# Performance work log

Hardware: AMD Instinct MI355X
Metric: run time of the kernel (lower is better)

## Reference

```python
import math
import jax
import jax.numpy as jnp
from jax import lax

D_MODEL = 1024
BATCH = 8
SEQ = 4096
DEPTH = 2

GRID_W = 64
CTX_LEN = 256
EPS = 1e-6
W_LRU = 256
LRU_BLOCKS = 4
LRU_BLK = W_LRU // LRU_BLOCKS
CONV_W = 4
LRU_C = 8.0
W_S5 = 256
S5_H = 16
S5_G = W_S5 // S5_H
S5_P = 64
DA_HEADS = 4
DA_DH = 64
DA_DV = 2 * DA_DH
W_DA = DA_HEADS * DA_DV
MIX_W = W_LRU + W_S5 + W_DA
SIDE_W = W_LRU + W_S5 + 2 * W_DA
IN_W = 2 * SIDE_W
SPLIT4 = (W_LRU, W_LRU + W_S5, W_LRU + W_S5 + W_DA)
Q_BLOCK = 128
ROPE_BASE = 10000.0
ROPE_F = DA_DH // 4


F32 = jnp.float32


def rms_norm(x, g):
    xf = x.astype(F32)
    y = xf * lax.rsqrt(jnp.mean(xf * xf, axis=-1, keepdims=True) + EPS)
    return (y * g.astype(F32)).astype(x.dtype)


def centred_dwconv(u, w, b):
    left = CONV_W // 2
    y = lax.conv_general_dilated(u, w.astype(u.dtype)[:, None, :], window_strides=(1,),
                                 padding=[(left, CONV_W - 1 - left)],
                                 dimension_numbers=('NWC', 'WIO', 'NWC'),
                                 feature_group_count=u.shape[-1])
    return y + b.astype(u.dtype)


def real_linear_op(e1, e2):
    a1, b1 = e1
    a2, b2 = e2
    return a1 * a2, a2 * b1 + b2


def complex_linear_op(e1, e2):
    ar1, ai1, br1, bi1 = e1
    ar2, ai2, br2, bi2 = e2
    return (ar1 * ar2 - ai1 * ai2, ar1 * ai2 + ai1 * ar2,
            ar2 * br1 - ai2 * bi1 + br2, ar2 * bi1 + ai2 * br1 + bi2)


def real_scan(a, b, h0, reverse):
    if h0 is not None:
        idx = a.shape[1] - 1 if reverse else 0
        b = b.at[:, idx].add(a[:, idx] * h0)
    _, h = lax.associative_scan(real_linear_op, (a, b), reverse=reverse, axis=1)
    return h


def block_diag(xb, w):
    y = jnp.einsum('btnc,ncd->btnd', xb, w.astype(F32))
    return y.reshape(xb.shape[0], xb.shape[1], -1)


def rglru_scans(u, conv_w, conv_b, wa, ba, wx, bx, lam, h0):
    bsz, t, _ = u.shape
    xc = centred_dwconv(u, conv_w, conv_b).astype(F32)
    xb = xc.reshape(bsz, t, LRU_BLOCKS, LRU_BLK)
    hs = []
    for d in range(2):
        gate_r = jax.nn.sigmoid(block_diag(xb, wa[d]) + ba[d].astype(F32))
        gate_i = jax.nn.sigmoid(block_diag(xb, wx[d]) + bx[d].astype(F32))
        log_a = -LRU_C * gate_r * jax.nn.softplus(-lam[d].astype(F32))
        a = jnp.exp(log_a)
        b = jnp.sqrt(-jnp.expm1(2.0 * log_a)) * (gate_i * xc)
        hs.append(real_scan(a, b, None if h0 is None else h0[d], reverse=(d == 1)))
    return hs


def s5_discretise(lam_re, lam_im, log_dt, b_re, b_im):
    lam_re = lam_re.astype(F32)
    lam_im = lam_im.astype(F32)
    dt = jnp.exp(log_dt.astype(F32))[:, None]
    mag = jnp.exp(lam_re * dt)
    ang = lam_im * dt
    ab_re = mag * jnp.cos(ang)
    ab_im = mag * jnp.sin(ang)
    nr = ab_re - 1.0
    ni = ab_im
    den = lam_re * lam_re + lam_im * lam_im
    cf_re = ((nr * lam_re + ni * lam_im) / den)[..., None]
    cf_im = ((ni * lam_re - nr * lam_im) / den)[..., None]
    b_re = b_re.astype(F32)
    b_im = b_im.astype(F32)
    return ab_re, ab_im, cf_re * b_re - cf_im * b_im, cf_re * b_im + cf_im * b_re


def s5_scan(u, disc, h0, reverse):
    ab_re, ab_im, bb_re, bb_im = disc
    bsz, t, _ = u.shape
    ug = u.astype(F32).reshape(bsz, t, S5_G, S5_H)
    bu_re = jnp.einsum('btgh,gph->btgp', ug, bb_re)
    bu_im = jnp.einsum('btgh,gph->btgp', ug, bb_im)
    if h0 is not None:
        idx = t - 1 if reverse else 0
        h_re, h_im = h0
        bu_re = bu_re.at[:, idx].add(ab_re * h_re - ab_im * h_im)
        bu_im = bu_im.at[:, idx].add(ab_re * h_im + ab_im * h_re)
    a_re = jnp.broadcast_to(ab_re, bu_re.shape)
    a_im = jnp.broadcast_to(ab_im, bu_im.shape)
    _, _, s_re, s_im = lax.associative_scan(complex_linear_op, (a_re, a_im, bu_re, bu_im),
                                            reverse=reverse, axis=1)
    return s_re, s_im


def final_state(states, reverse):
    idx = 0 if reverse else -1
    return states[0][:, idx], states[1][:, idx]


def s5_output(u, states, c_re, c_im, d_skip, w_glu, b_glu):
    uf = u.astype(F32)
    bsz, t, _ = u.shape
    y = d_skip.astype(F32) * uf
    for d in range(2):
        s_re, s_im = states[d]
        r = (jnp.einsum('btgp,ghp->btgh', s_re, c_re[d].astype(F32))
             - jnp.einsum('btgp,ghp->btgh', s_im, c_im[d].astype(F32)))
        y = y + r.reshape(bsz, t, W_S5)
    z = jax.nn.gelu(y)
    return z * jax.nn.sigmoid(z @ w_glu.astype(F32) + b_glu.astype(F32))


def rot_half(x, ang):
    f = ang.shape[-1]
    cos = jnp.cos(ang).astype(x.dtype)[:, None, None, :]
    sin = jnp.sin(ang).astype(x.dtype)[:, None, None, :]
    x1, x2 = x[..., :f], x[..., f:]
    return jnp.concatenate([x1 * cos - x2 * sin, x2 * cos + x1 * sin], axis=-1)


def rope_axial(x, ang_row, ang_col):
    half = x.shape[-1] // 2
    return jnp.concatenate([rot_half(x[..., :half], ang_row), rot_half(x[..., half:], ang_col)], axis=-1)


def diff_softmax_attend(q, k, v, lam):
    s = jnp.einsum('bqhmd,bkhmd->bhmqk', q, k).astype(F32) * (DA_DH ** -0.5)
    p = jax.nn.softmax(s, axis=-1)
    w = p[:, :, 0] - lam * p[:, :, 1]
    return jnp.einsum('bhqk,bkhe->bqhe', w.astype(v.dtype), v)


def latent_diff_attention(q, k_all, v_all, lam):
    bsz, t = q.shape[:2]
    nb = t // Q_BLOCK
    qb = jnp.moveaxis(q.reshape(bsz, nb, Q_BLOCK, DA_HEADS, 2, DA_DH), 1, 0)
    ob = lax.map(lambda qq: diff_softmax_attend(qq, k_all, v_all, lam), qb)
    return jnp.moveaxis(ob, 0, 1).reshape(bsz, t, DA_HEADS, DA_DV)


def combine_branches(h_lru, s5_st, u_s5, o_att, g_lru, g_s5, g_att,
                     c_re, c_im, d_skip, w_glu, b_glu, da_g, lam_init, w_out):
    dtype = g_lru.dtype
    bsz, t, _ = g_lru.shape
    y_a = (h_lru[0] + h_lru[1]) * jax.nn.silu(g_lru.astype(F32))
    y_s = s5_output(u_s5, s5_st, c_re, c_im, d_skip, w_glu, b_glu) * jax.nn.silu(g_s5.astype(F32))
    o = rms_norm(o_att, da_g).astype(F32) * (1.0 - lam_init)
    y_d = o.reshape(bsz, t, W_DA) * jax.nn.silu(g_att.astype(F32))
    y = jnp.concatenate([y_a.astype(dtype), y_s.astype(dtype), y_d.astype(dtype)], axis=-1)
    return y @ w_out


def setup_inputs(seed: int = 0) -> dict:
    key = jax.random.key(seed)
    ks = iter(jax.random.split(key, 32))
    L, D = DEPTH, D_MODEL

    def nrm(shape, scale):
        return scale * jax.random.normal(next(ks), shape, F32)

    x = nrm((BATCH, SEQ, D), 1.0)
    c = nrm((BATCH, D), 1.0)
    ctx = nrm((BATCH, CTX_LEN, D), 1.0)
    c_ctx = nrm((D,), 1.0)
    norm_g = 1.0 + nrm((L, D), 0.02)
    w_mod = nrm((L, D, 3 * D), 0.5 * D ** -0.5)
    b_mod = nrm((L, 3 * D), 0.02)
    w_in = nrm((L, D, IN_W), D ** -0.5)
    w_out = nrm((L, MIX_W, D), MIX_W ** -0.5)
    lru_conv_w = nrm((L, CONV_W, W_LRU), CONV_W ** -0.5)
    lru_conv_b = nrm((L, W_LRU), 0.02)
    lru_wa = nrm((L, 2, LRU_BLOCKS, LRU_BLK, LRU_BLK), LRU_BLK ** -0.5)
    lru_ba = nrm((L, 2, W_LRU), 0.02)
    lru_wx = nrm((L, 2, LRU_BLOCKS, LRU_BLK, LRU_BLK), LRU_BLK ** -0.5)
    lru_bx = nrm((L, 2, W_LRU), 0.02)
    a_pow = jax.random.uniform(next(ks), (L, 2, W_LRU), F32, 0.9, 0.999)
    a0 = a_pow ** (1.0 / LRU_C)
    lru_lam = jnp.log(a0) - jnp.log1p(-a0)
    s5_lam_re = -0.5 + nrm((L, 2, S5_G, S5_P), 0.01)
    s5_lam_im = jnp.pi * jnp.arange(S5_P, dtype=F32) + nrm((L, 2, S5_G, S5_P), 0.01)
    s5_log_dt = jax.random.uniform(next(ks), (L, 2, S5_G), F32, math.log(1e-3), math.log(1e-1))
    s5_b_re = nrm((L, 2, S5_G, S5_P, S5_H), (2 * S5_H) ** -0.5)
    s5_b_im = nrm((L, 2, S5_G, S5_P, S5_H), (2 * S5_H) ** -0.5)
    s5_c_re = nrm((L, 2, S5_G, S5_H, S5_P), 0.5)
    s5_c_im = nrm((L, 2, S5_G, S5_H, S5_P), 0.5)
    s5_d = nrm((L, W_S5), 1.0)
    s5_w_glu = nrm((L, W_S5, W_S5), W_S5 ** -0.5)
    s5_b_glu = nrm((L, W_S5), 0.02)
    da_lam = nrm((L, 2, 2, DA_DH), 0.1)
    da_norm_g = 1.0 + nrm((L, DA_DV), 0.02)
    final_g = 1.0 + nrm((D,), 0.02)
    return {'x': x, 'c': c, 'ctx': ctx, 'c_ctx': c_ctx, 'norm_g': norm_g,
            'w_mod': w_mod, 'b_mod': b_mod, 'w_in': w_in, 'w_out': w_out,
            'lru_conv_w': lru_conv_w, 'lru_conv_b': lru_conv_b, 'lru_wa': lru_wa, 'lru_ba': lru_ba,
            'lru_wx': lru_wx, 'lru_bx': lru_bx, 'lru_lam': lru_lam,
            's5_lam_re': s5_lam_re, 's5_lam_im': s5_lam_im, 's5_log_dt': s5_log_dt,
            's5_b_re': s5_b_re, 's5_b_im': s5_b_im, 's5_c_re': s5_c_re, 's5_c_im': s5_c_im,
            's5_d': s5_d, 's5_w_glu': s5_w_glu, 's5_b_glu': s5_b_glu,
            'da_lam': da_lam, 'da_norm_g': da_norm_g, 'final_g': final_g}


def reference(x, c, ctx, c_ctx, norm_g, w_mod, b_mod, w_in, w_out,
              lru_conv_w, lru_conv_b, lru_wa, lru_ba, lru_wx, lru_bx, lru_lam,
              s5_lam_re, s5_lam_im, s5_log_dt, s5_b_re, s5_b_im, s5_c_re, s5_c_im,
              s5_d, s5_w_glu, s5_b_glu, da_lam, da_norm_g, final_g):
    bsz, t, _ = x.shape
    tc = ctx.shape[1]
    rows = t // GRID_W
    row_pos = jnp.broadcast_to(jnp.arange(rows, dtype=F32)[:, None], (rows, GRID_W)).reshape(t)
    col_pos = jnp.broadcast_to(jnp.arange(GRID_W, dtype=F32)[None, :], (rows, GRID_W)).reshape(t)
    inv_freq = jnp.exp(-math.log(ROPE_BASE) * jnp.arange(ROPE_F, dtype=F32) / ROPE_F)
    ang_row = row_pos[:, None] * inv_freq[None, :]
    ang_col = col_pos[:, None] * inv_freq[None, :]

    silu_c = jax.nn.silu(c)
    silu_cc = jax.nn.silu(c_ctx)
    h = x
    hc = ctx
    for l in range(DEPTH):
        last = l == DEPTH - 1
        shift, scale, gate = jnp.split(silu_c @ w_mod[l] + b_mod[l], 3, axis=-1)
        shift_c, scale_c, gate_c = jnp.split(silu_cc @ w_mod[l] + b_mod[l], 3, axis=-1)
        n_lat = rms_norm(h, norm_g[l]) * (1.0 + scale[:, None]) + shift[:, None]
        n_ctx = rms_norm(hc, norm_g[l]) * (1.0 + scale_c) + shift_c
        p_lat = n_lat @ w_in[l]
        p_ctx = n_ctx @ (w_in[l][:, :SIDE_W] if last else w_in[l])
        ua_l, us_l, k_l, v_l = jnp.split(p_lat[..., :SIDE_W], SPLIT4, axis=-1)
        ga_l, gs_l, q_l, gd_l = jnp.split(p_lat[..., SIDE_W:], SPLIT4, axis=-1)
        ua_c, us_c, k_c, v_c = jnp.split(p_ctx[..., :SIDE_W], SPLIT4, axis=-1)
# ... rest of the reference not shown
```

## Files before the change

kernel.hip:

```cpp
#include <hip/hip_runtime.h>
#include <hip/hip_bf16.h>
#include <hip/hip_cooperative_groups.h>
#include <cstdio>
#include <cstdint>
namespace cg = cooperative_groups;

#ifndef MULTI
#define MULTI 0
#endif
#ifndef PROBE_DUP
#define PROBE_DUP 0
#endif

#define DI __device__ __forceinline__
typedef unsigned short u16;
using bf16x8 = __attribute__((ext_vector_type(8))) short;
using s16x4  = __attribute__((ext_vector_type(4))) short;
using f32x4  = __attribute__((ext_vector_type(4))) float;
using f32x16 = __attribute__((ext_vector_type(16))) float;
using u32x4  = __attribute__((ext_vector_type(4))) unsigned;

constexpr int NB = 8, TL = 4096, DM = 1024, TC = 256, SEQ = TC + TL, ROWS = NB * SEQ;
constexpr int INW = 3072;
constexpr int C_UA = 0, C_US = 256, C_K = 512, C_V = 1024, C_GA = 1536, C_GS = 1792, C_Q = 2048, C_GD = 2560;
// ... 200 lines not shown
    LDA(At, 1, 1); BAR; WAIT_L(0); MMA(1, 0, At, B0); MMA(1, 1, At, B1); BAR; }
  if (wr == 0) BAR;
  int fr_ = fr, fq_ = fq, wr_ = wr, wc_ = wc;
  asm volatile("" : "+v"(fr_), "+v"(fq_), "+s"(wr_), "+s"(wc_));
#define fr fr_
#define fq fq_
#define wr wr_
#define wc wc_
  const int b = brow / SEQ, s0 = brow % SEQ;
  if (MODE == 0) {
    const bool lat = s0 >= TC;
#pragma unroll
    for (int ai = 0; ai < 2; ++ai)
#pragma unroll
      for (int bj = 0; bj < 2; ++bj) {
        const int colbase = bcol + bj * HALF + wc * 32;
        const bool isrope = lat && ((colbase >= C_K && colbase < C_V) || (colbase >= C_Q && colbase < C_GD));
#pragma unroll
        for (int m = 0; m < 4; ++m) {
          const int lr = ai * HALF + wr * 64 + m * 16 + fr;
          f32x4 x1 = acc[ai][bj][m][0], x2 = acc[ai][bj][m][1];
          if (isrope) {
            const int t = s0 + lr - TC; const int pos = (colbase & 32) ? (t & 63) : (t >> 6);
            const f32x4 cs = *reinterpret_cast<const f32x4*>(p.rope + pos * 16 + fq * 4), sn = *reinterpret_cast<const f32x4*>(p.rope + 1024 + pos * 16 + fq * 4);
            const f32x4 o1 = x1 * cs - x2 * sn, o2 = x2 * cs + x1 * sn; x1 = o1; x2 = o2;
          }
          u16* dst = p.pbuf + (size_t)(brow + lr) * INW + colbase + fq * 4;
          uint2 w1, w2; w1.x = cvtpk(x1[0] + 0.f, x1[1] + 0.f); w1.y = cvtpk(x1[2] + 0.f, x1[3] + 0.f); w2.x = cvtpk(x2[0] + 0.f, x2[1] + 0.f); w2.y = cvtpk(x2[2] + 0.f, x2[3] + 0.f);
          *reinterpret_cast<uint2*>(dst) = w1; *reinterpret_cast<uint2*>(dst + 16) = w2;
        }
      }
  } else {
    const bool isctx = s0 < TC;
    const float* gate = p.mod + (l * 9 + (isctx ? 8 : b)) * 3072 + 2048;
    const float* srcb = isctx ? ((l == 0) ? p.ctx : p.hc) : ((l == 0) ? p.x : p.out);
    float* dstb = isctx ? p.hc : p.out;
    const size_t rbase = isctx ? (size_t)b * TC : ((size_t)b * TL - TC);
#pragma unroll
    for (int ai = 0; ai < 2; ++ai)
#pragma unroll
      for (int bj = 0; bj < 2; ++bj)
#pragma unroll
        for (int n = 0; n < 2; ++n) {
          const int col = bcol + bj * HALF + wc * 32 + n * 16 + fq * 4;
          const f32x4 gt = *reinterpret_cast<const f32x4*>(gate + col);
#pragma unroll
          for (int m = 0; m < 4; ++m) {
            const int lr = ai * HALF + wr * 64 + m * 16 + fr; const int s = s0 + lr;
            const size_t off = (rbase + s) * 1024 + col;
            const f32x4 sv = *reinterpret_cast<const f32x4*>(srcb + off);
            *reinterpret_cast<f32x4*>(dstb + off) = sv + gt * acc[ai][bj][m][n];
          }
        }
  }
  __syncthreads();
#undef fr
#undef fq
#undef wr
#undef wc
#undef SA
#undef SB
#undef STAGE
#undef LDA
#undef LDB
#undef MMA
}

template <int MODE>
DI void gemm_phase(const int tix, const Params& p, int l, const u16* A, const u16* Bt, int nN, char* smem) {
  constexpr int nM = ROWS / BM;
  const int nwg = nM * nN; const bool last = (l == 1);
  for (int T = blockIdx.x; T < nwg; T += gridDim.x) {
    int wgid = T;
    { int q = nwg / NXCD, r = nwg % NXCD, xcd = wgid % NXCD, off = wgid / NXCD; wgid = (xcd < r ? xcd * (q + 1) : r * (q + 1) + (xcd - r) * q) + off; }
    int nig = WGM * nN, gid = wgid / nig, fm = gid * WGM, gsz = min(nM - fm, WGM);
    int pm = fm + ((wgid % nig) % gsz), pn = (wgid % nig) / gsz;
    const bool isctx = (pm % 17) == 0;
    if (last && isctx && (MODE == 1 || pn >= 6)) continue;
    gemm_tile<MODE>(tix, p, l, A, Bt, pm * BM, pn * BM, (u16*)smem);
  }
}
}

namespace at {
constexpr int NW = 8, QBLK = 32, KVBLK = 64;
constexpr float SCALE = 0.125f, THR = 8.f;
constexpr int LDQ = INW, LDK = INW, LDO = 1024;
constexpr int SHM_V = KVBLK * 128 * 2, SHM_K = KVBLK * 64 * 2;
#define KSWZ(row, colB) ((row) * 128 + ((colB) ^ (((row) & 7) << 4)))
#define SBAR() __builtin_amdgcn_sched_barrier(0)

DI void partialSM(f32x16& p0, f32x16& p1, float& m_reg, float& mn, float& alpha) {
  constexpr float C = SCALE * 1.4426950408889634f;
  float pmax = p0[0];
  for (int r = 1; r < 16; ++r) pmax = fmaxf(pmax, p0[r]);
  for (int r = 0; r < 16; ++r) pmax = fmaxf(pmax, p1[r]);
  { auto rr = __builtin_amdgcn_permlane32_swap(__float_as_uint(pmax), __float_as_uint(pmax), false, false);
    pmax = fmaxf(__uint_as_float(rr[0]), __uint_as_float(rr[1])); }
  if (__builtin_expect(__all(pmax - m_reg <= THR / SCALE), 1)) { mn = m_reg; alpha = 1.f; }
  else { mn = fmaxf(m_reg, pmax); alpha = __builtin_amdgcn_exp2f((m_reg - mn) * C); m_reg = mn; }
  float mnC = -mn * C;
  for (int r = 0; r < 16; ++r) p0[r] = fmaf(p0[r], C, mnC);
  for (int r = 0; r < 16; ++r) p1[r] = fmaf(p1[r], C, mnC);
  for (int r = 0; r < 16; ++r) p0[r] = __builtin_amdgcn_exp2f(p0[r]);
}
DI void finishSM(f32x16& p0, f32x16& p1, float alpha, float& l_reg, bf16x8& pa0, bf16x8& pa1, bf16x8& pa2, bf16x8& pa3) {
  for (int r = 0; r < 16; ++r) p1[r] = __builtin_amdgcn_exp2f(p1[r]);
  float ps = 0;
  for (int r = 0; r < 16; ++r) ps += p0[r];
  for (int r = 0; r < 16; ++r) ps += p1[r];
  { auto rr = __builtin_amdgcn_permlane32_swap(__float_as_uint(ps), __float_as_uint(ps), false, false);
    ps = __uint_as_float(rr[0]) + __uint_as_float(rr[1]); }
  l_reg = l_reg * alpha + ps;
#define PK4(P, BASE, OUT) do { unsigned a0 = cvtpk(P[BASE + 0], P[BASE + 1]), a1 = cvtpk(P[BASE + 2], P[BASE + 3]);   \
    unsigned b0 = cvtpk(P[BASE + 4], P[BASE + 5]), b1 = cvtpk(P[BASE + 6], P[BASE + 7]);                              \
    auto r0 = __builtin_amdgcn_permlane32_swap(a0, b0, false, false); auto r1 = __builtin_amdgcn_permlane32_swap(a1, b1, false, false); \
    u32x4 w = {r0[0], r1[0], r0[1], r1[1]}; OUT = *reinterpret_cast<bf16x8*>(&w); } while (0)
  PK4(p0, 0, pa0); PK4(p0, 8, pa1); PK4(p1, 0, pa2); PK4(p1, 8, pa3);
#undef PK4
}
DI void qkt(f32x16& p0, f32x16& p1, const char* Ks, const bf16x8* qr, int r32, int hi) {
  p0 = f32x16{}; p1 = f32x16{};
#pragma unroll
  for (int d0 = 0; d0 < 4; ++d0) { int cb = (d0 * 16 + hi * 8) * 2;
    bf16x8 b0 = *reinterpret_cast<const bf16x8*>(Ks + KSWZ(r32, cb));
    bf16x8 b1 = *reinterpret_cast<const bf16x8*>(Ks + KSWZ(32 + r32, cb));
    p0 = MFMA32(b0, qr[d0], p0);
    p1 = MFMA32(b1, qr[d0], p1); }
}
DI int v_st(int k, int c) { const int kk = (k & ~0xC) | ((k & 4) << 1) | ((k & 8) >> 1); return ((kk >> 3) * 4 + (c >> 5)) * 512 + ((kk & 7) * 32 + (c & 31)) * 2; }
DI int v_rd_base(int lane) { return ((lane & 3) << 3) | (((lane >> 2) & 3) << 6) | (((lane >> 4) & 1) << 5) | (((lane >> 5) & 1) << 8); }
constexpr int v_rd_off(int d0, int ks, int half) { return d0 * 512 + ks * 4096 + half * 2048; }
template <int OFF> DI s16x4 tr_read(int vb) {
  s16x4 r; asm volatile("ds_read_b64_tr_b16 %0, %1 offset:%2" : "=&v"(r) : "v"(vb), "i"(OFF) : "memory"); return r;
}
template <int D0> DI void pv_one(f32x16& od, int vb, bf16x8 pa0, bf16x8 pa1, bf16x8 pa2, bf16x8 pa3) {
  const s16x4 l0 = tr_read<v_rd_off(D0, 0, 0)>(vb), h0 = tr_read<v_rd_off(D0, 0, 1)>(vb), l1 = tr_read<v_rd_off(D0, 1, 0)>(vb), h1 = tr_read<v_rd_off(D0, 1, 1)>(vb);
  const s16x4 l2 = tr_read<v_rd_off(D0, 2, 0)>(vb), h2 = tr_read<v_rd_off(D0, 2, 1)>(vb), l3 = tr_read<v_rd_off(D0, 3, 0)>(vb), h3 = tr_read<v_rd_off(D0, 3, 1)>(vb);
  asm volatile("s_waitcnt lgkmcnt(0)" ::: "memory"); SBAR();
#define PK(L, H) (bf16x8){L[0], L[1], L[2], L[3], H[0], H[1], H[2], H[3]}
  od = MFMA32(pa0, PK(l0, h0), od);
  od = MFMA32(pa1, PK(l1, h1), od);
  od = MFMA32(pa2, PK(l2, h2), od);
  od = MFMA32(pa3, PK(l3, h3), od);
#undef PK
}
DI void pv_d0(f32x16* o, int vb, bf16x8 pa0, bf16x8 pa1, bf16x8 pa2, bf16x8 pa3) {
  pv_one<0>(o[0], vb, pa0, pa1, pa2, pa3); pv_one<1>(o[1], vb, pa0, pa1, pa2, pa3); pv_one<2>(o[2], vb, pa0, pa1, pa2, pa3); pv_one<3>(o[3], vb, pa0, pa1, pa2, pa3);
}

DI void attn_body(const int tix, const u16* __restrict__ Qb, const u16* __restrict__ Kh, const u16* __restrict__ Vh, u16* __restrict__ Ob, int seq, char* lds) {
  const int tid = tix, wid = tid >> 6, lane = tid & 63, r32 = lane & 31, hi = lane >> 5;
  char* V_lds = lds; char* K_lds = lds + 2 * SHM_V;
  float* ws = (float*)(lds + 2 * SHM_V + 2 * SHM_K) + wid * 64; float* li_l = ws; float* al_l = ws + 32;
  float m_reg = -1e30f, l_reg = 0; f32x16 o[4] = {}; bf16x8 qr[4];
  const u16* Qw = Qb + (long)(wid * QBLK + r32) * LDQ + hi * 8;
#pragma unroll
  for (int d0 = 0; d0 < 4; ++d0) qr[d0] = *reinterpret_cast<const bf16x8*>(Qw + d0 * 16);
  const int sr = tid >> 4, sc = (tid & 15) * 8, vst0 = v_st(sr, sc), vst1 = v_st(32 + sr, sc);
  const int ksr = tid >> 3, ksc = (tid & 7) * 8, kst = KSWZ(ksr, ksc * 2);
  const int vb0 = (int)(uintptr_t)V_lds + v_rd_base(lane);
  struct { bf16x8 vs0, vs1, ks0; } sr_[2];
#define SLOAD(i, k0) do { sr_[i].vs0 = *reinterpret_cast<const bf16x8*>(&Vh[(long)((k0) + sr) * LDK + sc]); sr_[i].vs1 = *reinterpret_cast<const bf16x8*>(&Vh[(long)((k0) + 32 + sr) * LDK + sc]); \
    sr_[i].ks0 = *reinterpret_cast<const bf16x8*>(&Kh[(long)((k0) + ksr) * LDK + ksc]); } while (0)
#define SWRITE(b, i) do { *(bf16x8*)(V_lds + (b) * SHM_V + vst0) = sr_[i].vs0;          \
    *(bf16x8*)(V_lds + (b) * SHM_V + vst1) = sr_[i].vs1;               \
// ... 179 lines not shown
  for (int st_ = 0; st_ < SEQ / 256; ++st_) {
    const int sg0 = st_ * 256 + wid * 32;
    const bf16x8 ua = uan;
    { const int sgn = (st_ + 1 < SEQ / 256) ? sg0 + 256 : sg0; uan = *reinterpret_cast<const bf16x8*>(ubase + (size_t)smap(sgn + r, dir) * INW); }
    f32x16 z16 = {};
    f32x16 sre[2], sim[2];
    sre[0] = MFMA32(ua, bb[0], z16); sre[1] = MFMA32(ua, bb[1], z16); sim[0] = MFMA32(ua, bb[2], z16); sim[1] = MFMA32(ua, bb[3], z16);
    float cinr[2][4], cini[2][4];
#pragma unroll
    for (int st = 0; st < 2; ++st) {
      const float a_r = ar[st][0], a_i = ai[st][0];
      float Er[4], Ei[4];
#pragma unroll
      for (int g4 = 0; g4 < 4; ++g4) {
#pragma unroll
        for (int j = 1; j < 4; ++j) {
          const float pr = sre[st][4 * g4 + j - 1], pi = sim[st][4 * g4 + j - 1];
          sre[st][4 * g4 + j] += a_r * pr - a_i * pi;
          sim[st][4 * g4 + j] += a_r * pi + a_i * pr;
        }
        Er[g4] = sre[st][4 * g4 + 3]; Ei[g4] = sim[st][4 * g4 + 3];
      }
      float c_r = 0.f, c_i = 0.f;
      const float a4r = ar[st][3], a4i = ai[st][3];
#pragma unroll
      for (int g4 = 0; g4 < 4; ++g4) {
        const float oEr = __shfl_xor(Er[g4], 32), oEi = __shfl_xor(Ei[g4], 32);
        const float E0r = h ? oEr : Er[g4], E0i = h ? oEi : Ei[g4], E1r = h ? Er[g4] : oEr, E1i = h ? Ei[g4] : oEi;
        const float c0r = c_r, c0i = c_i;
        float nr = a4r * c_r - a4i * c_i + E0r, ni = a4r * c_i + a4i * c_r + E0i; c_r = nr; c_i = ni;
        const float c1r = c_r, c1i = c_i;
        nr = a4r * c_r - a4i * c_i + E1r; ni = a4r * c_i + a4i * c_r + E1i; c_r = nr; c_i = ni;
        cinr[st][g4] = h ? c1r : c0r; cini[st][g4] = h ? c1i : c0i;
      }
      if (h == 0) { exch[(wid * 32 + r) * 4 + st * 2] = c_r; exch[(wid * 32 + r) * 4 + st * 2 + 1] = c_i; }
    }
    __syncthreads();
#pragma unroll
    for (int st = 0; st < 2; ++st) {
      float tr = scr[st], ti = sci[st], mr = tr, mi = ti;
#pragma unroll
      for (int j = 0; j < 8; ++j) {
        const float er = exch[(j * 32 + r) * 4 + st * 2], ei = exch[(j * 32 + r) * 4 + st * 2 + 1];
        if (j == wid) { mr = tr; mi = ti; }
        const float nr = a32r[st] * tr - a32i[st] * ti + er, ni = a32r[st] * ti + a32i[st] * tr + ei; tr = nr; ti = ni;
      }
      scr[st] = tr; sci[st] = ti;
      float qr = h ? (ar[st][3] * mr - ai[st][3] * mi) : mr, qi = h ? (ar[st][3] * mi + ai[st][3] * mr) : mi;
#pragma unroll
      for (int g4 = 0; g4 < 4; ++g4) {
        const float cr_ = cinr[st][g4] + qr, ci_ = cini[st][g4] + qi;
        { const float nq = a8r_[st] * qr - a8i_[st] * qi; qi = a8r_[st] * qi + a8i_[st] * qr; qr = nq; }
#pragma unroll
        for (int j = 0; j < 4; ++j) {
          const int i = 4 * g4 + j;
          const float vr = sre[st][i] + ar[st][j] * cr_ - ai[st][j] * ci_;
          const float vi = sim[st][i] + ar[st][j] * ci_ + ai[st][j] * cr_;
          const int m = crow(i, h);
          const unsigned w = cvtpk(vr, vi);
          Sl[m * 136 + st * 32 + r] = (u16)(w & 0xffffu);
          Sl[m * 136 + 64 + st * 32 + r] = (u16)(w >> 16);
        }
      }
    }
    WAVE_SYNC();
#pragma unroll
    for (int mt = 0; mt < 2; ++mt) {
      f32x4 y = {};
#pragma unroll
      for (int s = 0; s < 4; ++s) {
        const bf16x8 a = *reinterpret_cast<const bf16x8*>(Sl + (mt * 16 + c16) * 136 + 32 * s + 8 * kq);
        y = __builtin_amdgcn_mfma_f32_16x16x32_bf16(a, cf[s], y, 0, 0, 0);
      }
#pragma unroll
      for (int j = 0; j < 4; ++j) { const int s = smap(sg0 + mt * 16 + kq * 4 + j, dir); yout[(size_t)s * 256] = f2bf(y[j]); }
    }
    __syncthreads();
  }
}

DI void phase_mix(const int tix, const Params& p, int l, char* smem, int* s_item, int cbase = 0) {
  const int tid = tix, wid = __builtin_amdgcn_readfirstlane(tid >> 6);
#define NEXT_ITEM(cidx) if (tid == 0) *s_item = atomicAdd(&p.counters[l * 8 + cbase + (cidx)], 1); __syncthreads(); const int item = *s_item; __syncthreads();
  for (int rep = 0; rep < ((PROBE_DUP & 1) ? 2 : 1); ++rep)
  for (;;) { NEXT_ITEM(0 + 3 * rep); if (item >= 128) break; lru_wg_item(tix, p, l, item, smem); }
  for (int rep = 0; rep < ((PROBE_DUP & 2) ? 2 : 1); ++rep)
  for (;;) { NEXT_ITEM(1 + 3 * rep); if (item >= 256) break; s5_wg_item(tix, p, l, item, smem); }
  const int n_att = 1024 + (l == 0 ? 64 : 0);
  for (int rep = 0; rep < ((PROBE_DUP & 4) ? 2 : 1); ++rep)
  for (;;) {
    NEXT_ITEM(2 + 3 * rep); if (item >= n_att) break;
    int b, hm, q0, seq;
    if (item < 1024) { const int qb = item & 15; hm = (item >> 4) & 7; b = item >> 7; q0 = TC + qb * 256; seq = SEQ; }
    else { const int a = item - 1024; hm = a & 7; b = a >> 3; q0 = 0; seq = TC; }
    const u16* base = p.pbuf + (size_t)b * SEQ * INW;
    at::attn_body(tix, base + (size_t)q0 * INW + C_Q + hm * 64, base + C_K + hm * 64, base + C_V + (hm >> 1) * 128,
                  p.obuf + ((size_t)b * SEQ + q0) * 1024 + hm * 128, seq, smem);
  }
#undef NEXT_ITEM
}

DI void unpack8(const bf16x8 v, float* f) {
#pragma unroll
  for (int k = 0; k < 8; ++k) f[k] = bf2f((u16)v[k]);
}
DI bf16x8 pack8(const float* f) {
  u32x4 w = {cvtpk(f[0], f[1]), cvtpk(f[2], f[3]), cvtpk(f[4], f[5]), cvtpk(f[6], f[7])};
  return *reinterpret_cast<bf16x8*>(&w);
}
DI void phase_combine(const int tix, const Params& p, int l, char* smem) {
  const int tid = tix, wid = tid >> 6, lane = tid & 63, r = lane & 31, h = lane >> 5;
  float* zf = (float*)smem;
  u16* zb = (u16*)(smem + 32 * 260 * 4);
  const float lam = p.lamv[l], onem = 1.f - p.lamv[2 + l];
  bf16x8 wg[16];
  { const u16* wt = p.wgluT + (size_t)l * 65536 + (size_t)(wid * 32 + r) * 256 + 8 * h;
#pragma unroll
    for (int s = 0; s < 16; ++s) wg[s] = *reinterpret_cast<const bf16x8*>(wt + 16 * s); }
  const float bglu = p.s5_b_glu[l * 256 + wid * 32 + r];
  const size_t DSTRIDE = (size_t)ROWS * 256;
  for (int item = blockIdx.x; item < ROWS / 32; item += gridDim.x) {
    const int row0 = item * 32;
    if (l == 1 && (row0 % SEQ) < TC) continue;
#pragma unroll
    for (int i = 0; i < 2; ++i) {
      const int id = tid + NTHR * i, rr = id >> 5, c8 = (id & 31) * 8; const size_t row = row0 + rr;
      const u16* pr = p.pbuf + row * INW;
      float h0[8], h1[8], y0[8], y1[8], ga[8], us[8], o[8], z[8];
      unpack8(*reinterpret_cast<const bf16x8*>(p.hl + row * 256 + c8), h0);
      unpack8(*reinterpret_cast<const bf16x8*>(p.hl + DSTRIDE + row * 256 + c8), h1);
      unpack8(*reinterpret_cast<const bf16x8*>(p.ys + row * 256 + c8), y0);
      unpack8(*reinterpret_cast<const bf16x8*>(p.ys + DSTRIDE + row * 256 + c8), y1);
      unpack8(*reinterpret_cast<const bf16x8*>(pr + C_GA + c8), ga);
      unpack8(*reinterpret_cast<const bf16x8*>(pr + C_US + c8), us);
      const f32x4 d0 = *reinterpret_cast<const f32x4*>(p.s5_d + l * 256 + c8), d1 = *reinterpret_cast<const f32x4*>(p.s5_d + l * 256 + c8 + 4);
#pragma unroll
      for (int k = 0; k < 8; ++k) {
        o[k] = (h0[k] + h1[k]) * silu_f(ga[k]);
        z[k] = gelu_tanh((k < 4 ? d0[k] : d1[k - 4]) * us[k] + y0[k] + y1[k]);
      }
      *reinterpret_cast<bf16x8*>(p.nbuf + row * 1024 + c8) = pack8(o);
      *reinterpret_cast<f32x4*>(zf + rr * 260 + c8) = f32x4{z[0], z[1], z[2], z[3]};
      *reinterpret_cast<f32x4*>(zf + rr * 260 + c8 + 4) = f32x4{z[4], z[5], z[6], z[7]};
      *reinterpret_cast<bf16x8*>(zb + rr * 264 + c8) = pack8(z);
    }
    __syncthreads();
    f32x16 acc = {};
#pragma unroll
    for (int s = 0; s < 16; ++s) {
      const bf16x8 a = *reinterpret_cast<const bf16x8*>(zb + r * 264 + 16 * s + 8 * h);
      acc = MFMA32(a, wg[s], acc);
    }
#pragma unroll
    for (int i = 0; i < 16; ++i) {
      const int m = crow(i, h), col = wid * 32 + r;
      const float zz = zf[m * 260 + col];
      zf[m * 260 + col] = zz * sigmoid_f(acc[i] + bglu);
    }
    __syncthreads();
#pragma unroll
    for (int i = 0; i < 2; ++i) {
      const int id = tid + NTHR * i, rr = id >> 5, c8 = (id & 31) * 8; const size_t row = row0 + rr;
      float gs[8], o[8];
      unpack8(*reinterpret_cast<const bf16x8*>(p.pbuf + row * INW + C_GS + c8), gs);
      const f32x4 g0 = *reinterpret_cast<const f32x4*>(zf + rr * 260 + c8), g1 = *reinterpret_cast<const f32x4*>(zf + rr * 260 + c8 + 4);
#pragma unroll
      for (int k = 0; k < 8; ++k) o[k] = (k < 4 ? g0[k] : g1[k - 4]) * silu_f(gs[k]);
      *reinterpret_cast<bf16x8*>(p.nbuf + row * 1024 + 256 + c8) = pack8(o);
    }
#pragma unroll
    for (int it = 0; it < 4; ++it) {
      const int pair = (tid >> 4) + 32 * it, rr = pair >> 2, head = pair & 3, e8 = (tid & 15) * 8; const size_t row = row0 + rr;
      float o1[8], o2[8], gd[8], v[8], o[8];
      unpack8(*reinterpret_cast<const bf16x8*>(p.obuf + row * 1024 + head * 256 + e8), o1);
      unpack8(*reinterpret_cast<const bf16x8*>(p.obuf + row * 1024 + head * 256 + 128 + e8), o2);
      unpack8(*reinterpret_cast<const bf16x8*>(p.pbuf + row * INW + C_GD + head * 128 + e8), gd);
      const f32x4 n0 = *reinterpret_cast<const f32x4*>(p.da_norm_g + l * 128 + e8), n1 = *reinterpret_cast<const f32x4*>(p.da_norm_g + l * 128 + e8 + 4);
      float ss = 0.f;
#pragma unroll
      for (int k = 0; k < 8; ++k) { v[k] = o1[k] - lam * o2[k]; ss += v[k] * v[k]; }
      ss += __shfl_xor(ss, 1); ss += __shfl_xor(ss, 2); ss += __shfl_xor(ss, 4); ss += __shfl_xor(ss, 8);
// ... 39 lines not shown
DI unsigned xb_xcc_id() { return (unsigned)__builtin_amdgcn_s_getreg((3 << 11) | 20) & 0xFu; }
#define XB_SPIN(cond, bar) do { unsigned _sp = 0; while (cond) { __builtin_amdgcn_s_sleep(1); \
    if ((++_sp & 255u) == 0u) { if (xb_ld(&(bar)[XB_TMO])) break; if (_sp > XB_SPIN_CAP) { atomicAdd(&(bar)[XB_TMO], 1u); break; } } } } while (0)
struct XcdBarrier { unsigned* bar; unsigned x; volatile LAS unsigned* st; };
DI XcdBarrier xcd_barrier_post(int tid, unsigned* bar, volatile LAS unsigned* st) {
  XcdBarrier b; b.bar = bar; b.x = xb_xcc_id(); b.st = st;
  if (tid == 0) (void)xb_add(&bar[XB_XCNT(b.x)], 1u);
  return b;
}
DI void xcd_barrier_complete(unsigned* bar, unsigned x, unsigned& nloc, unsigned& nx) {
  const unsigned G = gridDim.x;
  unsigned sum, cnt, mine, sp = 0u;
  for (;;) {
    sum = 0u; cnt = 0u; mine = 0u;
#pragma unroll
    for (unsigned j = 0; j < 16; ++j) { const unsigned c = xb_ld(&bar[XB_XCNT(j)]); sum += c; cnt += (c > 0u) ? 1u : 0u; mine = (j == x) ? c : mine; }
    if (sum == G) break;
    __builtin_amdgcn_s_sleep(1);
    if ((++sp & 255u) == 0u) { if (xb_ld(&bar[XB_TMO])) break; if (sp > XB_SPIN_CAP) { atomicAdd(&bar[XB_TMO], 1u); break; } }
  }
  nloc = mine > 0u ? mine : 1u; nx = cnt > 0u ? cnt : 1u;
}
DI void xcd_barrier(int tid, const XcdBarrier& b) {
  asm volatile("s_waitcnt vmcnt(0)" ::: "memory");
  __syncthreads();
  if (tid == 0) {
    unsigned* bar = b.bar;
    __builtin_amdgcn_s_waitcnt(0);
    unsigned nloc = b.st[0], nx = b.st[1];
    if (nloc == 0u) { xcd_barrier_complete(bar, b.x, nloc, nx); b.st[0] = nloc; b.st[1] = nx; }
    const unsigned old = xb_add(&bar[XB_XSUB(b.x)], 1u);
    const unsigned gen = old / nloc;
    if (old + 1u == (gen + 1u) * nloc) {
      __builtin_amdgcn_fence(__ATOMIC_RELEASE, "agent");
      asm volatile("s_waitcnt vmcnt(0)" ::: "memory");
      const unsigned og = xb_add(&bar[XB_TOP], 1u);
      const unsigned tg = og / nx;
      if (og + 1u == (tg + 1u) * nx) xb_add(&bar[XB_TOPGEN], 1u);
      else XB_SPIN(xb_ld(&bar[XB_TOPGEN]) == tg, bar);
      __builtin_amdgcn_fence(__ATOMIC_ACQUIRE, "agent");
      xb_add(&bar[XB_XGEN(b.x)], 1u);
      asm volatile("s_waitcnt vmcnt(0)" ::: "memory");
    } else {
      XB_SPIN(xb_ld(&bar[XB_XGEN(b.x)]) == gen, bar);
      __builtin_amdgcn_fence(__ATOMIC_ACQUIRE, "agent");
      asm volatile("s_waitcnt vmcnt(0)" ::: "memory");
    }
  }
  __syncthreads();
}

#if MULTI
template <int K> __global__ void __launch_bounds__(NTHR) phase_kernel(Params p, int ph) {
  extern __shared__ __attribute__((aligned(16))) char smem[];
  __shared__ int s_item;
  const int wid_s = __builtin_amdgcn_readfirstlane((int)__builtin_amdgcn_workitem_id_x() >> 6);
  const int l = (ph - 1) / 5;
  if (K == 0) phase_prep(tid_opaque(wid_s), p, smem);
  else if (K == 6) phase_final(tid_opaque(wid_s), p);
  else if (K == 1) phase_norm(tid_opaque(wid_s), p, l);
  else if (K == 2) gm::gemm_phase<0>(tid_opaque(wid_s), p, l, p.nbuf, p.winT + (size_t)l * 3072 * 1024, 12, smem);
  else if (K == 3) phase_mix(tid_opaque(wid_s), p, l, smem, &s_item);
  else if (K == 4) phase_combine(tid_opaque(wid_s), p, l, smem);
  else gm::gemm_phase<1>(tid_opaque(wid_s), p, l, p.nbuf, p.woutT + (size_t)l * 1024 * 1024, 4, smem);
}
template <int K> static void launch_phase(const Params& p, int ph, hipStream_t stream) {
  (void)hipFuncSetAttribute((const void*)phase_kernel<K>, hipFuncAttributeMaxDynamicSharedMemorySize, LDS_BYTES);
  hipLaunchKernelGGL(phase_kernel<K>, dim3(256), dim3(NTHR), LDS_BYTES, stream, p, ph);
}
#else
__global__ void __launch_bounds__(NTHR) mega_kernel(Params p) {
  extern __shared__ __attribute__((aligned(16))) char smem[];
  __shared__ uint4 sh_words;
  int* s_item = (int*)&sh_words;
  const int wid_s = __builtin_amdgcn_readfirstlane((int)__builtin_amdgcn_workitem_id_x() >> 6);
  cg::grid_group grid = cg::this_grid();
  if (tid_opaque(wid_s) == 0) sh_words = make_uint4(0u, 0u, 0u, 0u);
  __syncthreads();
  XcdBarrier xb = xcd_barrier_post(tid_opaque(wid_s), p.xbar, (volatile LAS unsigned*)((unsigned*)&sh_words + 2));
#define GSYNC() xcd_barrier(tid_opaque(wid_s), xb)
  for (int rep = 0; rep < ((PROBE_DUP & 64) ? 2 : 1); ++rep) { phase_prep(tid_opaque(wid_s), p, smem); grid.sync(); }
  for (int l = 0; l < 2; ++l) {
    for (int rep = 0; rep < ((PROBE_DUP & 8) ? 2 : 1); ++rep) { phase_norm(tid_opaque(wid_s), p, l); GSYNC(); }
    for (int rep = 0; rep < ((PROBE_DUP & 16) ? 2 : 1); ++rep) { gm::gemm_phase<0>(tid_opaque(wid_s), p, l, p.nbuf, p.winT + (size_t)l * 3072 * 1024, 12, smem); GSYNC(); }
    for (int rep = 0; rep < ((PROBE_DUP & 128) ? 2 : 1); ++rep) { phase_mix(tid_opaque(wid_s), p, l, smem, s_item, rep * 3); GSYNC(); }
    for (int rep = 0; rep < ((PROBE_DUP & 32) ? 2 : 1); ++rep) { phase_combine(tid_opaque(wid_s), p, l, smem); GSYNC(); }
    for (int rep = 0; rep < (((PROBE_DUP & 256) && l == 0) ? 2 : 1); ++rep) { gm::gemm_phase<1>(tid_opaque(wid_s), p, l, p.nbuf, p.woutT + (size_t)l * 1024 * 1024, 4, smem); GSYNC(); }
  }
  phase_final(tid_opaque(wid_s), p);
#undef GSYNC
}
#endif

extern "C" void kernel_launch(void* const* d_in, const int* in_sizes, int n_in, void* d_out, int out_size, void* d_ws, size_t ws_size, hipStream_t stream) {
  Params p{};
  const float** pf = (const float**)&p;
  for (int i = 0; i < 29; ++i) pf[i] = (const float*)d_in[i];
  p.out = (float*)d_out;
  char* w = (char*)d_ws; size_t off = 0;
  auto take = [&](size_t bytes) { char* r = w + off; off += (bytes + 255) & ~(size_t)255; return r; };
  p.nbuf = (u16*)take((size_t)ROWS * 1024 * 2);
  p.pbuf = (u16*)take((size_t)ROWS * INW * 2);
  p.hl = (u16*)take((size_t)2 * ROWS * 256 * 2);
  p.ys = (u16*)take((size_t)2 * ROWS * 256 * 2);
  p.obuf = (u16*)take((size_t)ROWS * 1024 * 2);
  p.winT = (u16*)take((size_t)2 * 3072 * 1024 * 2);
  p.woutT = (u16*)take((size_t)2 * 1024 * 1024 * 2);
  p.wgluT = (u16*)take((size_t)2 * 65536 * 2);
  p.bbT = (u16*)take((size_t)64 * 2 * 64 * 16 * 2);
  p.cc = (u16*)take((size_t)131072 * 2);
  p.lruWT = (u16*)take((size_t)32 * 4096 * 2);
  p.hc = (float*)take((size_t)NB * TC * 1024 * 4);
  p.mod = (float*)take((size_t)2 * 9 * 3072 * 4);
  p.sa = (float*)take((size_t)4096 * 2 * 4);
  p.rope = (float*)take((size_t)2048 * 4);
  p.lamv = (float*)take(256);
  p.counters = (int*)take(256);
  p.xbar = (unsigned*)take((size_t)XCD_BAR_WORDS * 4);
  if (off > ws_size) { fprintf(stderr, "kernel_launch: workspace too small: need %zu have %zu\n", off, ws_size); return; }
#if MULTI
  launch_phase<0>(p, 0, stream);
  for (int l = 0; l < 2; ++l) {
    launch_phase<1>(p, 1 + 5 * l, stream); launch_phase<2>(p, 2 + 5 * l, stream); launch_phase<3>(p, 3 + 5 * l, stream);
    launch_phase<4>(p, 4 + 5 * l, stream); launch_phase<5>(p, 5 + 5 * l, stream);
  }
  launch_phase<6>(p, 11, stream);
#else
  static int grid_blocks = 0;
  if (!grid_blocks) {
    int dev = 0, cus = 0, per_cu = 0;
    hipGetDevice(&dev);
    hipDeviceGetAttribute(&cus, hipDeviceAttributeMultiprocessorCount, dev);
    hipFuncSetAttribute((const void*)mega_kernel, hipFuncAttributeMaxDynamicSharedMemorySize, LDS_BYTES);
    hipOccupancyMaxActiveBlocksPerMultiprocessor(&per_cu, (const void*)mega_kernel, NTHR, LDS_BYTES);
    if (per_cu < 1) per_cu = 1;
    grid_blocks = cus * per_cu;
  }
  (void)hipMemsetAsync(p.xbar, 0, (size_t)XCD_BAR_WORDS * 4, stream);
  void* args[] = {&p};
  hipError_t e = hipLaunchCooperativeKernel((const void*)mega_kernel, dim3(grid_blocks), dim3(NTHR), args, LDS_BYTES, stream);
  if (e != hipSuccess) fprintf(stderr, "cooperative launch failed: %s (grid %d)\n", hipGetErrorString(e), grid_blocks);
#endif
}
```

Before: 2.566 ms.

## Replace per-tile GEMM phases with persistent streaming GEMM prefetching across tiles

Adds a persistent GEMM loop that walks a static tile schedule and prefetches the next tile's first K-slices into LDS during the current tile's last iterations, so there is no pipeline drain or refill between tiles. The schedule skips the context rows that are not needed in the last layer explicitly, instead of testing and skipping them. It also moves attention ahead of the LRU and S5 work items in the mix phase so the long attention items are handed out first. The cost is a complex hand-scheduled pipeline with barriers and wait counts that must be exactly right for correctness.

```diff
diff --git a/kernel.hip b/kernel.hip
--- a/kernel.hip
+++ b/kernel.hip
@@ -306,6 +306,174 @@
 }
 }
 
+
+namespace pg {
+#define PG_LAS __attribute__((address_space(3)))
+constexpr int BM = 256, BK = 64, HALF = 128, HTB = HALF * BK * 2, NXCD = 8, WGM = 8, KD = 1024;
+struct Unit { int pm, pn; };
+struct Sched {
+  int kind, nN, G, c;
+  DI bool next(int i, Unit& u) const {
+    const int nMv = (kind == 0) ? 136 : 128, main = nMv * nN, total = main + (kind == 2 ? 48 : 0);
+    const int L = i * G + c; if (L >= total) return false;
+    if (L >= main) { const int e = L - main; u.pm = (e / 6) * 17; u.pn = e % 6; return true; }
+    int wgid = L; { const int q = main / NXCD, r = main % NXCD, xcd = wgid % NXCD, off = wgid / NXCD; wgid = (xcd < r ? xcd * (q + 1) : r * (q + 1) + (xcd - r) * q) + off; }
+    const int nig = WGM * nN, gid = wgid / nig, fm = gid * WGM, gsz = (nMv - fm) < WGM ? (nMv - fm) : WGM;
+    const int v = fm + ((wgid % nig) % gsz); u.pn = (wgid % nig) / gsz;
+    u.pm = (kind == 0) ? v : (v + v / 16 + 1);
+    return true;
+  }
+};
+struct EpiIn {
+  const Params& p; int l;
+  DI void operator()(const f32x4 (&acc)[2][2][4][2], const Unit& u, int wr, int wc, int fr, int fq) const {
+    const int brow = u.pm * BM, bcol = u.pn * BM;
+    const int s0 = brow % SEQ; const bool lat = s0 >= TC;
+#pragma unroll
+    for (int ai = 0; ai < 2; ++ai)
+#pragma unroll
+      for (int bj = 0; bj < 2; ++bj) {
+        const int colbase = bcol + bj * HALF + wc * 32;
+        const bool isrope = lat && ((colbase >= C_K && colbase < C_V) || (colbase >= C_Q && colbase < C_GD));
+#pragma unroll
+        for (int m = 0; m < 4; ++m) {
+          const int lr = ai * HALF + wr * 64 + m * 16 + fr;
+          f32x4 x1 = acc[ai][bj][m][0], x2 = acc[ai][bj][m][1];
+          if (isrope) {
+            const int t = s0 + lr - TC; const int pos = (colbase & 32) ? (t & 63) : (t >> 6);
+            const f32x4 cs = *reinterpret_cast<const f32x4*>(p.rope + pos * 16 + fq * 4), sn = *reinterpret_cast<const f32x4*>(p.rope + 1024 + pos * 16 + fq * 4);
+            const f32x4 o1 = x1 * cs - x2 * sn, o2 = x2 * cs + x1 * sn; x1 = o1; x2 = o2;
+          }
+          u16* dst = p.pbuf + (size_t)(brow + lr) * INW + colbase + fq * 4;
+          uint2 w1, w2; w1.x = cvtpk(x1[0] + 0.f, x1[1] + 0.f); w1.y = cvtpk(x1[2] + 0.f, x1[3] + 0.f); w2.x = cvtpk(x2[0] + 0.f, x2[1] + 0.f); w2.y = cvtpk(x2[2] + 0.f, x2[3] + 0.f);
+          *reinterpret_cast<uint2*>(dst) = w1; *reinterpret_cast<uint2*>(dst + 16) = w2;
+        }
+      }
+  }
+};
+struct EpiOut {
+  const Params& p; int l;
+  DI void operator()(const f32x4 (&acc)[2][2][4][2], const Unit& u, int wr, int wc, int fr, int fq) const {
+    const int brow = u.pm * BM, bcol = u.pn * BM;
+    const int b = brow / SEQ, s0 = brow % SEQ; const bool isctx = s0 < TC;
+    const float* gate = p.mod + (l * 9 + (isctx ? 8 : b)) * 3072 + 2048;
+    const float* srcb = isctx ? ((l == 0) ? p.ctx : p.hc) : ((l == 0) ? p.x : p.out);
+    float* dstb = isctx ? p.hc : p.out;
+    const size_t rbase = isctx ? (size_t)b * TC : ((size_t)b * TL - TC);
+#pragma unroll
+    for (int ai = 0; ai < 2; ++ai)
+#pragma unroll
+      for (int bj = 0; bj < 2; ++bj)
+#pragma unroll
+        for (int n = 0; n < 2; ++n) {
+          const int col = bcol + bj * HALF + wc * 32 + n * 16 + fq * 4;
+          const f32x4 gt = *reinterpret_cast<const f32x4*>(gate + col);
+#pragma unroll
+          for (int m = 0; m < 4; ++m) {
+            const int lr = ai * HALF + wr * 64 + m * 16 + fr; const int s = s0 + lr;
+            const size_t off = (rbase + s) * 1024 + col;
+            const f32x4 sv = *reinterpret_cast<const f32x4*>(srcb + off);
+            *reinterpret_cast<f32x4*>(dstb + off) = sv + gt * acc[ai][bj][m][n];
+          }
+        }
+  }
+};
+
+template <class Epi>
+DI void gemm_stream(const int tix, PG_LAS unsigned char* lds, const u16* Ab, const u16* Btb, const Sched& S, const Epi& E) {
+  const int tid = tix, wid = __builtin_amdgcn_readfirstlane(tid >> 6), lane = tid & 63, wr = wid >> 2, wc = wid & 3, fr = lane & 15, fq = lane >> 4;
+  constexpr int K = KD, nt = K / BK;
+  unsigned voffA[2];
+#pragma unroll
+  for (int i = 0; i < 2; ++i) { int R, C; gm::stage_rc(tid * 16 + i * 8192, R, C); voffA[i] = (unsigned)(R * K + C) * 2u; }
+  const size_t kstep = (size_t)(BK * 2);
+  const size_t hstep = (size_t)HALF * K * 2;
+  const size_t tstep = 2 * hstep;
+  const unsigned ldsw = (unsigned)wid * 1024u;
+  const int aoff = gm::lds_byte(wr * 64 + fr, fq * 8), boff = gm::lds_byte(wc * 32 + fr, fq * 8);
+#define PG_SA(b, h) (((b) * 2 + (h)) * HTB)
+#define PG_SB(b, h) ((4 + (b) * 2 + (h)) * HTB)
+#define PG_STAGE(bufoff, gbase) do { _Pragma("unroll") for (int _i = 0; _i < 2; ++_i) \
+    __builtin_amdgcn_global_load_lds((const unsigned*)((const char*)(gbase) + voffA[_i]), (PG_LAS unsigned*)(lds + (bufoff) + ldsw + _i * 8192), 16, 0, 0); } while (0)
+#define PG_LDA(dst, b, h) do { _Pragma("unroll") for (int m = 0; m < 4; ++m) _Pragma("unroll") for (int k = 0; k < 2; ++k) dst[m][k] = *(const PG_LAS bf16x8*)(lds + PG_SA(b, h) + aoff + m * 2048 + k * 1024); } while (0)
+#define PG_LDB(dst, b, h) do { _Pragma("unroll") for (int n = 0; n < 2; ++n) _Pragma("unroll") for (int k = 0; k < 2; ++k) dst[n][k] = *(const PG_LAS bf16x8*)(lds + PG_SB(b, h) + boff + n * 2048 + k * 1024); } while (0)
+#define PG_MMA(ai, bj, At, Bt) do { __builtin_amdgcn_s_setprio(1); _Pragma("unroll") for (int m = 0; m < 4; ++m) _Pragma("unroll") for (int n = 0; n < 2; ++n) _Pragma("unroll") for (int k = 0; k < 2; ++k) \
+    acc[ai][bj][m][n] = __builtin_amdgcn_mfma_f32_16x16x32_bf16(Bt[n][k], At[m][k], acc[ai][bj][m][n], 0, 0, 0); __builtin_amdgcn_s_setprio(0); } while (0)
+#define PG_WAIT_V(n) asm volatile("s_waitcnt vmcnt(" #n ")" ::: "memory")
+#define PG_WAIT_L(n) asm volatile("s_waitcnt lgkmcnt(" #n ")" ::: "memory")
+#define PG_BAR __builtin_amdgcn_s_barrier()
+#define PG_SCHED __builtin_amdgcn_sched_barrier(0)
+  Unit cur, nxt; int ui = 0;
+  if (!S.next(0, cur)) return;
+  f32x4 acc[2][2][4][2];
+#pragma unroll
+  for (int a = 0; a < 2; ++a)
+#pragma unroll
+    for (int b = 0; b < 2; ++b)
+#pragma unroll
+      for (int m = 0; m < 4; ++m)
+#pragma unroll
+        for (int n = 0; n < 2; ++n) acc[a][b][m][n] = (f32x4){0.f, 0.f, 0.f, 0.f};
+  bf16x8 At[4][2], B0[2][2], B1[2][2];
+  const char* cA = (const char*)Ab + (size_t)cur.pm * tstep; const char* cB = (const char*)Btb + (size_t)cur.pn * tstep;
+  PG_STAGE(PG_SB(0, 0), cB); PG_STAGE(PG_SA(0, 0), cA); PG_STAGE(PG_SB(0, 1), cB + hstep); PG_STAGE(PG_SA(0, 1), cA + hstep);
+  if (wr == 1) PG_BAR;
+  PG_WAIT_V(4); PG_BAR;
+  PG_STAGE(PG_SB(1, 0), cB + kstep); PG_STAGE(PG_SA(1, 0), cA + kstep); PG_STAGE(PG_SB(1, 1), cB + hstep + kstep);
+  PG_WAIT_V(6); PG_BAR;
+  for (;;) {
+    const bool has_next = S.next(ui + 1, nxt);
+    const char* nA = has_next ? (const char*)Ab + (size_t)nxt.pm * tstep : cA; const char* nB = has_next ? (const char*)Btb + (size_t)nxt.pn * tstep : cB;
+    for (int t = 0; t < nt; t += 2) {
+      const bool last = (t == nt - 2);
+      const char* a1 = cA + (size_t)(t + 1) * kstep;
+      const char* a2 = last ? nA : cA + (size_t)(t + 2) * kstep; const char* b2 = last ? nB : cB + (size_t)(t + 2) * kstep;
+      const char* a3 = a2 + kstep; const char* b3 = b2 + kstep;
+      PG_LDB(B0, 0, 0); PG_SCHED; PG_LDA(At, 0, 0); PG_STAGE(PG_SA(1, 1), a1 + hstep);
+      PG_WAIT_L(8); PG_BAR; PG_WAIT_L(0); PG_MMA(0, 0, At, B0); PG_BAR; PG_SCHED;
+      PG_LDB(B1, 0, 1); PG_STAGE(PG_SB(0, 0), b2);
+      PG_BAR; PG_WAIT_L(0); PG_MMA(0, 1, At, B1); PG_BAR;
+      PG_LDA(At, 0, 1); PG_STAGE(PG_SA(0, 0), a2);
+      PG_BAR; PG_WAIT_L(0); PG_MMA(1, 0, At, B0); PG_BAR; PG_SCHED;
+      PG_STAGE(PG_SB(0, 1), b2 + hstep);
+      PG_WAIT_V(6); PG_BAR; PG_MMA(1, 1, At, B1); PG_BAR;
+      PG_LDB(B0, 1, 0); PG_SCHED; PG_LDA(At, 1, 0); PG_STAGE(PG_SA(0, 1), a2 + hstep);
+      PG_WAIT_L(8); PG_BAR; PG_WAIT_L(0); PG_MMA(0, 0, At, B0); PG_BAR; PG_SCHED;
+      PG_LDB(B1, 1, 1); PG_STAGE(PG_SB(1, 0), b3);
+      PG_BAR; PG_WAIT_L(0); PG_MMA(0, 1, At, B1); PG_BAR;
+      PG_LDA(At, 1, 1); PG_STAGE(PG_SA(1, 0), a3);
+      PG_BAR; PG_WAIT_L(0); PG_MMA(1, 0, At, B0); PG_BAR; PG_SCHED;
+      PG_STAGE(PG_SB(1, 1), b3 + hstep);
+      PG_WAIT_V(6); PG_BAR; PG_MMA(1, 1, At, B1); PG_BAR;
+    }
+    E(acc, cur, wr, wc, fr, fq);
+    if (!has_next) break;
+#pragma unroll
+    for (int a = 0; a < 2; ++a)
+#pragma unroll
+      for (int b = 0; b < 2; ++b)
+#pragma unroll
+        for (int m = 0; m < 4; ++m)
+#pragma unroll
+          for (int n = 0; n < 2; ++n) acc[a][b][m][n] = (f32x4){0.f, 0.f, 0.f, 0.f};
+    cur = nxt; cA = nA; cB = nB; ++ui;
+  }
+  PG_WAIT_V(0);
+  if (wr == 0) PG_BAR;
+  PG_BAR;
+#undef PG_SA
+#undef PG_SB
+#undef PG_STAGE
+#undef PG_LDA
+#undef PG_LDB
+#undef PG_MMA
+#undef PG_WAIT_V
+#undef PG_WAIT_L
+#undef PG_BAR
+#undef PG_SCHED
+}
+}
+
 namespace at {
 constexpr int NW = 8, QBLK = 32, KVBLK = 64;
 constexpr float SCALE = 0.125f, THR = 8.f;
@@ -651,10 +819,6 @@
 DI void phase_mix(const int tix, const Params& p, int l, char* smem, int* s_item, int cbase = 0) {
   const int tid = tix, wid = __builtin_amdgcn_readfirstlane(tid >> 6);
 #define NEXT_ITEM(cidx) if (tid == 0) *s_item = atomicAdd(&p.counters[l * 8 + cbase + (cidx)], 1); __syncthreads(); const int item = *s_item; __syncthreads();
-  for (int rep = 0; rep < ((PROBE_DUP & 1) ? 2 : 1); ++rep)
-  for (;;) { NEXT_ITEM(0 + 3 * rep); if (item >= 128) break; lru_wg_item(tix, p, l, item, smem); }
-  for (int rep = 0; rep < ((PROBE_DUP & 2) ? 2 : 1); ++rep)
-  for (;;) { NEXT_ITEM(1 + 3 * rep); if (item >= 256) break; s5_wg_item(tix, p, l, item, smem); }
   const int n_att = 1024 + (l == 0 ? 64 : 0);
   for (int rep = 0; rep < ((PROBE_DUP & 4) ? 2 : 1); ++rep)
   for (;;) {
@@ -666,6 +830,10 @@
     at::attn_body(tix, base + (size_t)q0 * INW + C_Q + hm * 64, base + C_K + hm * 64, base + C_V + (hm >> 1) * 128,
                   p.obuf + ((size_t)b * SEQ + q0) * 1024 + hm * 128, seq, smem);
   }
+  for (int rep = 0; rep < ((PROBE_DUP & 1) ? 2 : 1); ++rep)
+  for (;;) { NEXT_ITEM(0 + 3 * rep); if (item >= 128) break; lru_wg_item(tix, p, l, item, smem); }
+  for (int rep = 0; rep < ((PROBE_DUP & 2) ? 2 : 1); ++rep)
+  for (;;) { NEXT_ITEM(1 + 3 * rep); if (item >= 256) break; s5_wg_item(tix, p, l, item, smem); }
 #undef NEXT_ITEM
 }
 
@@ -871,10 +1039,10 @@
   for (int rep = 0; rep < ((PROBE_DUP & 64) ? 2 : 1); ++rep) { phase_prep(tid_opaque(wid_s), p, smem); grid.sync(); }
   for (int l = 0; l < 2; ++l) {
     for (int rep = 0; rep < ((PROBE_DUP & 8) ? 2 : 1); ++rep) { phase_norm(tid_opaque(wid_s), p, l); GSYNC(); }
-    for (int rep = 0; rep < ((PROBE_DUP & 16) ? 2 : 1); ++rep) { gm::gemm_phase<0>(tid_opaque(wid_s), p, l, p.nbuf, p.winT + (size_t)l * 3072 * 1024, 12, smem); GSYNC(); }
+    for (int rep = 0; rep < ((PROBE_DUP & 16) ? 2 : 1); ++rep) { pg::gemm_stream(tid_opaque(wid_s), (PG_LAS unsigned char*)smem, p.nbuf, p.winT + (size_t)l * 3072 * 1024, pg::Sched{l == 0 ? 0 : 2, 12, (int)gridDim.x, (int)blockIdx.x}, pg::EpiIn{p, l}); GSYNC(); }
     for (int rep = 0; rep < ((PROBE_DUP & 128) ? 2 : 1); ++rep) { phase_mix(tid_opaque(wid_s), p, l, smem, s_item, rep * 3); GSYNC(); }
     for (int rep = 0; rep < ((PROBE_DUP & 32) ? 2 : 1); ++rep) { phase_combine(tid_opaque(wid_s), p, l, smem); GSYNC(); }
-    for (int rep = 0; rep < (((PROBE_DUP & 256) && l == 0) ? 2 : 1); ++rep) { gm::gemm_phase<1>(tid_opaque(wid_s), p, l, p.nbuf, p.woutT + (size_t)l * 1024 * 1024, 4, smem); GSYNC(); }
+    for (int rep = 0; rep < (((PROBE_DUP & 256) && l == 0) ? 2 : 1); ++rep) { pg::gemm_stream(tid_opaque(wid_s), (PG_LAS unsigned char*)smem, p.nbuf, p.woutT + (size_t)l * 1024 * 1024, pg::Sched{l == 0 ? 0 : 1, 4, (int)gridDim.x, (int)blockIdx.x}, pg::EpiOut{p, l}); GSYNC(); }
   }
   phase_final(tid_opaque(wid_s), p);
 #undef GSYNC
```

After: 2.537 ms. About the same (-1.1%).
